# Kernel tuning notes

Measured on AMD Instinct MI355X. Metric: run time of the kernel, lower is better.

The kernel has to match this reference:

```python
import jax, jax.numpy as jnp
from jax import lax

D_MODEL = 1024
BATCH = 8
SEQ = 4096
DEPTH = 1
DEC_BATCH = 8
DEC_SEQ = 32

CHUNK = 64
EPS = 1e-6
GLA_HEADS = 4
GLA_DK = 128
GLA_DV = 256
GLA_RANK = 16
GLA_TAU = 16.0
SWA_HEADS = 16
SWA_KV_HEADS = 2
SWA_HD = 64
SWA_GROUP = SWA_HEADS // SWA_KV_HEADS
WINDOW = 128
WIN_CHUNKS = WINDOW // CHUNK
D_FF = 2816

GLA_QK_W = GLA_HEADS * GLA_DK
GLA_V_W = GLA_HEADS * GLA_DV
SWA_Q_W = SWA_HEADS * SWA_HD
SWA_KV_W = SWA_KV_HEADS * SWA_HD
SPLITS = (GLA_QK_W, GLA_QK_W, GLA_V_W, GLA_V_W, GLA_RANK,
          SWA_Q_W, SWA_KV_W, SWA_KV_W, D_MODEL, D_MODEL)
IN_W = sum(SPLITS)


def rmsnorm(x, g):
    xf = x.astype(jnp.float32)
    y = xf * lax.rsqrt(jnp.mean(xf * xf, axis=-1, keepdims=True) + EPS)
    return (y * g.astype(jnp.float32)).astype(x.dtype)


def half_swiglu(x, norm_g, w_in, w_out):
    h = rmsnorm(x, norm_g)
    gate, up = jnp.split(h @ w_in, 2, axis=-1)
    return x + 0.5 * ((jax.nn.silu(gate) * up) @ w_out)


def in_projection(h, w_in):
    idx, off = [], 0
    for s in SPLITS[:-1]:
        off += s
        idx.append(off)
    return jnp.split(h @ w_in, idx, axis=-1)


def gla_features(q, k, v, glr, w_gate_up, b_gate):
    B, T, _ = q.shape
    def heads(a, d):
        return a.reshape(B, T, GLA_HEADS, d).transpose(0, 2, 1, 3)
    q = heads(q, GLA_DK) * (GLA_DK ** -0.5)
    k = heads(k, GLA_DK)
    v = heads(v, GLA_DV)
    logit = (glr @ w_gate_up + b_gate).astype(jnp.float32)
    log_alpha = heads(jax.nn.log_sigmoid(logit) / GLA_TAU, GLA_DK)
    return q, k, v, log_alpha


def gla_block(S, q, k, v, la):
    q, k, v = (a.astype(jnp.float32) for a in (q, k, v))
    L = q.shape[2]
    b = jnp.cumsum(la, axis=2)
    causal = jnp.arange(L)[:, None] >= jnp.arange(L)[None, :]
    diff = b[:, :, :, None, :] - b[:, :, None, :, :]
    decay = jnp.exp(jnp.where(causal[None, None, :, :, None], diff, -jnp.inf))
    A = jnp.einsum('bhtd,bhsd,bhtsd->bhts', q, k, decay)
    o = A @ v + jnp.einsum('bhtd,bhde->bhte', q * jnp.exp(b), S)
    bL = b[:, :, -1:, :]
    S_new = jnp.exp(bL[:, :, 0, :])[..., None] * S + \
        jnp.einsum('bhsd,bhse->bhde', k * jnp.exp(bL - b), v)
    return S_new, o


def gla_prompt(q, k, v, la):
    B, H, S, _ = q.shape
    nc = S // CHUNK
    def blocks(a):
        return a.reshape(B, H, nc, CHUNK, a.shape[-1]).transpose(2, 0, 1, 3, 4)
    S0 = jnp.zeros((B, H, GLA_DK, GLA_DV), jnp.float32)
    S_fin, o = lax.scan(lambda s, c: gla_block(s, *c), S0,
                        (blocks(q), blocks(k), blocks(v), blocks(la)))
    o = o.transpose(1, 2, 0, 3, 4).reshape(B, H, S, GLA_DV)
    return o, S_fin


def sink_softmax(s, sinks):
    sk = sinks.astype(jnp.float32).reshape(SWA_KV_HEADS, SWA_GROUP)[:, :, None, None]
    m = jnp.maximum(jnp.max(s, axis=-1, keepdims=True), sk)
    p = jnp.exp(s - m)
    return p / (jnp.sum(p, axis=-1, keepdims=True) + jnp.exp(sk - m))


def swa_prompt(q, k, v, sinks):
    B, S, _ = q.shape
    nc = S // CHUNK
    nk = (WIN_CHUNKS + 1) * CHUNK
    pad = WIN_CHUNKS * CHUNK
    q = q.reshape(B, nc, CHUNK, SWA_KV_HEADS, SWA_GROUP, SWA_HD)
    k = k.reshape(B, S, SWA_KV_HEADS, SWA_HD)
    v = v.reshape(B, S, SWA_KV_HEADS, SWA_HD)
    def band(a):
        ap = jnp.pad(a, ((0, 0), (pad, 0), (0, 0), (0, 0)))
        ap = ap.reshape(B, nc + WIN_CHUNKS, CHUNK, SWA_KV_HEADS, SWA_HD)
        return jnp.concatenate([ap[:, i:i + nc] for i in range(WIN_CHUNKS + 1)], axis=2)
    kb, vb = band(k), band(v)
    key_pos = (jnp.arange(nc) * CHUNK)[:, None] - pad + jnp.arange(nk)[None, :]
    valid = key_pos >= 0
    s = jnp.einsum('bcqkgd,bcjkd->bckgqj', q, kb).astype(jnp.float32) * (SWA_HD ** -0.5)
    s = jnp.where(valid[None, :, None, None, None, :], s, -jnp.inf)
    p = sink_softmax(s, sinks)
    o = jnp.einsum('bckgqj,bcjkd->bcqkgd', p.astype(vb.dtype), vb).reshape(B, S, SWA_Q_W)
    return o, k[:, -WINDOW:], v[:, -WINDOW:]


def swa_sample(q, k, v, sinks, cache_k, cache_v):
    B, T, _ = q.shape
    q = q.reshape(B, T, SWA_KV_HEADS, SWA_GROUP, SWA_HD)
    k_all = jnp.concatenate([cache_k.astype(k.dtype), k.reshape(B, T, SWA_KV_HEADS, SWA_HD)], axis=1)
    v_all = jnp.concatenate([cache_v.astype(v.dtype), v.reshape(B, T, SWA_KV_HEADS, SWA_HD)], axis=1)
    s = jnp.einsum('bqkgd,bjkd->bkgqj', q, k_all).astype(jnp.float32) * (SWA_HD ** -0.5)
    p = sink_softmax(s, sinks)
    o = jnp.einsum('bkgqj,bjkd->bqkgd', p.astype(v_all.dtype), v_all).reshape(B, T, SWA_Q_W)
    n = cache_k.shape[1]
    return o, k_all[:, -n:], v_all[:, -n:]


def token_mixing(x, norm_g, w_in, w_gate_up, b_gate, gla_norm_g, sinks,
                 w_br_gla, w_br_swa, w_out, state_gla=None, cache_k=None, cache_v=None):
    B, T, _ = x.shape
    h = rmsnorm(x, norm_g)
    gq, gk, gv, gr, glr, sq, sk, sv, gate_gla, gate_swa = in_projection(h, w_in)
    q, k, v, la = gla_features(gq, gk, gv, glr, w_gate_up, b_gate)
    if state_gla is None:
        o_gla, s_gla = gla_prompt(q, k, v, la)
    else:
        s_gla, o_gla = gla_block(state_gla.astype(jnp.float32), q, k, v, la)
    o_gla = rmsnorm(o_gla, gla_norm_g).astype(h.dtype)
    o_gla = o_gla.transpose(0, 2, 1, 3).reshape(B, T, GLA_V_W) * jax.nn.silu(gr)
    if cache_k is None:
        o_swa, k_keep, v_keep = swa_prompt(sq, sk, sv, sinks)
    else:
        o_swa, k_keep, v_keep = swa_sample(sq, sk, sv, sinks, cache_k, cache_v)
    merged = jax.nn.sigmoid(gate_gla) * (o_gla @ w_br_gla) + jax.nn.sigmoid(gate_swa) * (o_swa @ w_br_swa)
    return x + merged @ w_out, s_gla, k_keep, v_keep


def macaron_layer(x, ffn1, mix, ffn2, state_gla=None, cache_k=None, cache_v=None):
    x = half_swiglu(x, *ffn1)
    x, s_gla, k_keep, v_keep = token_mixing(x, *mix, state_gla=state_gla, cache_k=cache_k, cache_v=cache_v)
    x = half_swiglu(x, *ffn2)
    return x, s_gla, k_keep, v_keep


def setup_inputs(seed: int = 0) -> dict:
    key = jax.random.key(seed)
    ks = jax.random.split(key, 24)
    f32 = jnp.float32
    def nrm(k, shape, scale):
        return jax.random.normal(k, shape, f32) * scale
    L = DEPTH
    return {
        "x_prompt": nrm(ks[0], (BATCH, SEQ, D_MODEL), 1.0),
        "x_sample": nrm(ks[1], (DEC_BATCH, DEC_SEQ, D_MODEL), 1.0),
        "state_gla": nrm(ks[2], (L, DEC_BATCH, GLA_HEADS, GLA_DK, GLA_DV), 1.0),
        "cache_swa_k": nrm(ks[3], (L, DEC_BATCH, WINDOW, SWA_KV_HEADS, SWA_HD), 1.0),
        "cache_swa_v": nrm(ks[4], (L, DEC_BATCH, WINDOW, SWA_KV_HEADS, SWA_HD), 1.0),
        "norm_ffn1": 1.0 + nrm(ks[5], (L, D_MODEL), 0.02),
        "w_ffn1_in": nrm(ks[6], (L, D_MODEL, 2 * D_FF), D_MODEL ** -0.5),
        "w_ffn1_out": nrm(ks[7], (L, D_FF, D_MODEL), D_FF ** -0.5),
        "norm_mix": 1.0 + nrm(ks[8], (L, D_MODEL), 0.02),
        "w_in": nrm(ks[9], (L, D_MODEL, IN_W), D_MODEL ** -0.5),
        "w_gla_gate_up": nrm(ks[10], (L, GLA_RANK, GLA_QK_W), GLA_RANK ** -0.5),
        "b_gla_gate": nrm(ks[11], (L, GLA_QK_W), 0.1),
        "gla_norm": 1.0 + nrm(ks[12], (L, GLA_DV), 0.02),
        "swa_sinks": nrm(ks[13], (L, SWA_HEADS), 0.5),
        "w_branch_gla": nrm(ks[14], (L, GLA_V_W, D_MODEL), GLA_V_W ** -0.5),
        "w_branch_swa": nrm(ks[15], (L, SWA_Q_W, D_MODEL), SWA_Q_W ** -0.5),
        "w_out": nrm(ks[16], (L, D_MODEL, D_MODEL), D_MODEL ** -0.5),
        "norm_ffn2": 1.0 + nrm(ks[17], (L, D_MODEL), 0.02),
        "w_ffn2_in": nrm(ks[18], (L, D_MODEL, 2 * D_FF), D_MODEL ** -0.5),
        "w_ffn2_out": nrm(ks[19], (L, D_FF, D_MODEL), D_FF ** -0.5),
        "norm_final": 1.0 + nrm(ks[20], (D_MODEL,), 0.02),
    }


def reference(x_prompt, x_sample, state_gla, cache_swa_k, cache_swa_v,
              norm_ffn1, w_ffn1_in, w_ffn1_out, norm_mix, w_in, w_gla_gate_up, b_gla_gate,
              gla_norm, swa_sinks, w_branch_gla, w_branch_swa, w_out,
              norm_ffn2, w_ffn2_in, w_ffn2_out, norm_final):
    yp, ys = x_prompt, x_sample
    sg_p, sk_p, sv_p, sg_s, sk_s, sv_s = [], [], [], [], [], []
    for l in range(DEPTH):
        ffn1 = (norm_ffn1[l], w_ffn1_in[l], w_ffn1_out[l])
        mix = (norm_mix[l], w_in[l], w_gla_gate_up[l], b_gla_gate[l], gla_norm[l], swa_sinks[l],
               w_branch_gla[l], w_branch_swa[l], w_out[l])
        ffn2 = (norm_ffn2[l], w_ffn2_in[l], w_ffn2_out[l])
        yp, g_p, k_p, v_p = macaron_layer(yp, ffn1, mix, ffn2)
        ys, g_s, k_s, v_s = macaron_layer(ys, ffn1, mix, ffn2, state_gla[l], cache_swa_k[l], cache_swa_v[l])
        sg_p.append(g_p); sk_p.append(k_p); sv_p.append(v_p)
        sg_s.append(g_s); sk_s.append(k_s); sv_s.append(v_s)
    y_prompt = rmsnorm(yp, norm_final)
    y_sample = rmsnorm(ys, norm_final)
    return (y_prompt, y_sample,
            jnp.stack(sg_p), jnp.stack(sk_p), jnp.stack(sv_p),
            jnp.stack(sg_s), jnp.stack(sk_s), jnp.stack(sv_s))
```

## Files before the change

kernel.hip:

```cpp
#include <hip/hip_runtime.h>
#include <hip/hip_cooperative_groups.h>
#include <cstdio>
#include <cstdint>
namespace cg = cooperative_groups;


constexpr int D = 1024, NB = 8, SEQ = 4096, DEC_T = 32;
constexpr int MP = NB * SEQ, MS = NB * DEC_T, M = MP + MS;
constexpr int FF = 2816;
constexpr int GH = 4, GDK = 128, GDV = 256, GRANK = 16;
constexpr int SH = 16, SKV = 2, SHD = 64, WINDOW = 128;
constexpr float EPS = 1e-6f;
constexpr float LOG2E = 1.4426950408889634f;
constexpr int NA = 18 * 256;
constexpr int NBP = 8 * 256;
constexpr int S_GQ = 0, S_GK = 512, S_GV = 1024, S_GR = 2048, S_GLR = 3072, S_SQ = 3088, S_SK = 4112, S_SV = 4240, S_GG = 4368, S_GS = 5392, IN_W = 6416;

constexpr size_t O_Y = 0;
constexpr size_t O_SGP = (size_t)M * D;
constexpr size_t O_CKP = O_SGP + (size_t)NB * GH * GDK * GDV;
constexpr size_t O_CVP = O_CKP + (size_t)NB * WINDOW * SKV * SHD;
constexpr size_t O_SGS = O_CVP + (size_t)NB * WINDOW * SKV * SHD;
constexpr size_t O_CKS = O_SGS + (size_t)NB * GH * GDK * GDV;
constexpr size_t O_CVS = O_CKS + (size_t)NB * WINDOW * SKV * SHD;
// ... 902 lines not shown
    const char* bQ = (const char*)(a.ws + WS_T0) + ((size_t)row0 * D + h * 128) * 2;
    const char* bK = (const char*)(a.ws + WS_T7) + (size_t)uid * 16384;
    const char* bV = (const char*)(a.ws + WS_T1) + ((size_t)row0 * D + h * 256 + es * 64) * 2;
    const char* bG = (const char*)(a.ws + WS_GDEC) + (size_t)uid * 512;
    const v4u z = {0u, 0u, 0u, 0u};
    R.a = z; if (!SAMP || (tid >> 3) < DEC_T) R.a = *(const v4u*)(bA + O.a);
#pragma unroll
    for (int j = 0; j < 2; ++j) { R.q[j] = z; if (!SAMP || j == 0) R.q[j] = *(const v4u*)(bQ + O.q + j * 65536); }
#pragma unroll
    for (int j = 0; j < 2; ++j) R.kt[j] = *(const v4u*)(bK + O.k + j * 8192);
    R.v = z; if (!SAMP || lane < DEC_T) R.v = *(const v4u*)(bV + O.v);
    R.g4 = *(const f32x4*)(bG + O.g);
}
__device__ __forceinline__ void h2_stage(const H2Regs& R, LAS unsigned char* lds, int tid, int lane, int wave) {
    { const int t = tid >> 3, ch = tid & 7; *(LAS v4u*)(lds + H2_A_OFF + t * H2_A_LD + ch * 16) = R.a; }
#pragma unroll
    for (int j = 0; j < 2; ++j) { const int p = tid + 512 * j; *(LAS v4u*)(lds + H2_Q_OFF + (p >> 4) * H2_Q_LD + (p & 15) * 16) = R.q[j]; *(LAS v4u*)(lds + H2_KT_OFF + (p >> 3) * H2_KT_LD + (p & 7) * 16) = R.kt[j]; }
    { LAS unsigned short* vt = (LAS unsigned short*)(lds + H2_VT_OFF + (wave * 8) * H2_VT_LD + lane * 2); const unsigned w_[4] = {R.v.x, R.v.y, R.v.z, R.v.w};
#pragma unroll
      for (int i = 0; i < 4; ++i) { vt[(2 * i) * (H2_VT_LD / 2)] = (unsigned short)(w_[i] & 0xffffu); vt[(2 * i + 1) * (H2_VT_LD / 2)] = (unsigned short)(w_[i] >> 16); } }
}
template <bool SAMP> __device__ __forceinline__ void g2_item(const Args& a, Frame& F, int bh, int es) {
    const int tid = F.tid, lane = F.lane, wave = F.wave, fr = lane & 15, fq = lane >> 4;
    constexpr int nch = SAMP ? 1 : 64; const int b = bh >> 2, h = bh & 3;
    const int tb = wave >> 1, eb0 = (wave & 1) * 2;
    bf16* OG = (bf16*)(a.ws + WS_T1);
    LAS unsigned char* lds0 = F.lds;
    H2Off OF; OF.a = (unsigned)((tid >> 3) * 512 + (tid & 7) * 16); OF.q = (unsigned)((tid >> 4) * 2048 + (tid & 15) * 16); OF.k = (unsigned)(tid * 16);
    OF.v = (unsigned)(lane * 2048 + wave * 16); OF.g = (unsigned)((16 * wave + 4 * fq) * 4); OF.o = (unsigned)(((tb * 16 + fr) * D + eb0 * 16 + 4 * fq) * 2);
    f32x4 S[4];
#pragma unroll
    for (int eb = 0; eb < 4; ++eb)
#pragma unroll
        for (int r = 0; r < 4; ++r) S[eb][r] = SAMP ? a.in[2][((size_t)bh * 128 + 16 * wave + 4 * fq + r) * 256 + es * 64 + eb * 16 + fr] : 0.f;
    H2Regs R0, R1, R2;
#define H2_LOADC(R, cc) do { const int c_ = (cc) < nch ? (cc) : nch - 1; \
        h2_load<SAMP>(R, a, OF, SAMP ? MP + b * DEC_T : b * SEQ + c_ * 64, SAMP ? NB * 64 * GH + bh : (b * 64 + c_) * GH + h, h, es, tid, lane); } while (0)
#define H2_STEP(R, NXT, cc, PAR) do { \
        const int row0 = SAMP ? MP + b * DEC_T : b * SEQ + (cc) * 64; \
        LAS unsigned char* lds = lds0 + (PAR) * H2_BUF; \
        asm volatile("" : "+v"(R.a), "+v"(R.q[0]), "+v"(R.q[1]), "+v"(R.kt[0]), "+v"(R.kt[1]), "+v"(R.v), "+v"(R.g4)); \
        h2_stage(R, lds, tid, lane, wave); \
        const f32x4 g4 = R.g4; \
        _Pragma("unroll") for (int eb = 0; eb < 4; ++eb) { v2u o; o.x = pk2(S[eb][0], S[eb][1]); o.y = pk2(S[eb][2], S[eb][3]); *(LAS v2u*)(lds + H2_ST_OFF + (eb * 16 + fr) * H2_ST_LD + (16 * wave + 4 * fq) * 2) = o; } \
        LDS_BAR(); \
        if (!SAMP) H2_LOADC(NXT, (cc) + 2); \
        { bf16x8 afr[2], qfr[4], vo[2][2], sf[2][4]; \
          _Pragma("unroll") for (int ks = 0; ks < 2; ++ks) afr[ks] = *(const LAS bf16x8*)(lds + H2_A_OFF + (tb * 16 + fr) * H2_A_LD + ks * 64 + fq * 16); \
          _Pragma("unroll") for (int kd = 0; kd < 4; ++kd) qfr[kd] = *(const LAS bf16x8*)(lds + H2_Q_OFF + (tb * 16 + fr) * H2_Q_LD + kd * 64 + fq * 16); \
          _Pragma("unroll") for (int j = 0; j < 2; ++j) { \
              _Pragma("unroll") for (int ks = 0; ks < 2; ++ks) vo[j][ks] = *(const LAS bf16x8*)(lds + H2_VT_OFF + ((eb0 + j) * 16 + fr) * H2_VT_LD + ks * 64 + fq * 16); \
              _Pragma("unroll") for (int kd = 0; kd < 4; ++kd) sf[j][kd] = *(const LAS bf16x8*)(lds + H2_ST_OFF + ((eb0 + j) * 16 + fr) * H2_ST_LD + kd * 64 + fq * 16); } \
          asm volatile("s_waitcnt lgkmcnt(0)" ::: "memory"); __builtin_amdgcn_sched_barrier(0); \
          f32x4 acc0 = {0.f, 0.f, 0.f, 0.f}, acc1 = {0.f, 0.f, 0.f, 0.f}; \
          _Pragma("unroll") for (int ks = 0; ks < 2; ++ks) { acc0 = __builtin_amdgcn_mfma_f32_16x16x32_bf16(vo[0][ks], afr[ks], acc0, 0, 0, 0); acc1 = __builtin_amdgcn_mfma_f32_16x16x32_bf16(vo[1][ks], afr[ks], acc1, 0, 0, 0); } \
          _Pragma("unroll") for (int kd = 0; kd < 4; ++kd) { acc0 = __builtin_amdgcn_mfma_f32_16x16x32_bf16(sf[0][kd], qfr[kd], acc0, 0, 0, 0); acc1 = __builtin_amdgcn_mfma_f32_16x16x32_bf16(sf[1][kd], qfr[kd], acc1, 0, 0, 0); } \
          __builtin_amdgcn_sched_barrier(0); \
          bf16x8 kfr[2], vb[4][2]; \
          _Pragma("unroll") for (int ks = 0; ks < 2; ++ks) kfr[ks] = *(const LAS bf16x8*)(lds + H2_KT_OFF + (16 * wave + fr) * H2_KT_LD + ks * 64 + fq * 16); \
          _Pragma("unroll") for (int eb = 0; eb < 4; ++eb) _Pragma("unroll") for (int ks = 0; ks < 2; ++ks) vb[eb][ks] = *(const LAS bf16x8*)(lds + H2_VT_OFF + (eb * 16 + fr) * H2_VT_LD + ks * 64 + fq * 16); \
          _Pragma("unroll") for (int eb = 0; eb < 4; ++eb) S[eb] = S[eb] * g4; \
          asm volatile("s_waitcnt lgkmcnt(0)" ::: "memory"); __builtin_amdgcn_sched_barrier(0); \
          _Pragma("unroll") for (int ks = 0; ks < 2; ++ks) _Pragma("unroll") for (int eb = 0; eb < 4; ++eb) S[eb] = __builtin_amdgcn_mfma_f32_16x16x32_bf16(kfr[ks], vb[eb][ks], S[eb], 0, 0, 0); \
          if (!SAMP || tb < 2) { v2u o; o.x = pk2(acc0[0], acc0[1]); o.y = pk2(acc0[2], acc0[3]); *(v2u*)((char*)OG + ((size_t)row0 * D + h * 256 + es * 64) * 2 + OF.o) = o; \
                                 o.x = pk2(acc1[0], acc1[1]); o.y = pk2(acc1[2], acc1[3]); *(v2u*)((char*)OG + ((size_t)row0 * D + h * 256 + es * 64) * 2 + OF.o + 32) = o; } } \
    } while (0)
    H2_LOADC(R0, 0); if (!SAMP) H2_LOADC(R1, 1);
    LDS_BAR();
    if (SAMP) { H2_STEP(R0, R2, 0, 0); }
    else {
        H2_STEP(R0, R2, 0, 0); H2_STEP(R1, R0, 1, 1);
        for (int c = 2; c < 62; c += 6) { H2_STEP(R2, R1, c, 0); H2_STEP(R0, R2, c + 1, 1); H2_STEP(R1, R0, c + 2, 0); H2_STEP(R2, R1, c + 3, 1); H2_STEP(R0, R2, c + 4, 0); H2_STEP(R1, R0, c + 5, 1); }
        H2_STEP(R2, R1, 62, 0); H2_STEP(R0, R2, 63, 1);
    }
#undef H2_STEP
#undef H2_LOADC
    float* so = a.out + (SAMP ? O_SGS : O_SGP);
#pragma unroll
    for (int eb = 0; eb < 4; ++eb)
#pragma unroll
        for (int r = 0; r < 4; ++r) so[((size_t)bh * 128 + 16 * wave + 4 * fq + r) * 256 + es * 64 + eb * 16 + fr] = S[eb][r];
}

template <int NACC> __device__ __forceinline__ void sg_kloop(f32x4 (&c)[NACC], const bf16* ap, const bf16* (&bp)[NACC], int K) {
#pragma unroll 8
    for (int k0 = 0; k0 < K; k0 += 32) {
        const bf16x8 a = *(const bf16x8*)(ap + k0);
#pragma unroll
        for (int i = 0; i < NACC; ++i) { const bf16x8 b = *(const bf16x8*)(bp[i] + k0); c[i] = __builtin_amdgcn_mfma_f32_16x16x32_bf16(b, a, c[i], 0, 0, 0); }
    }
}
__device__ __forceinline__ float sg_rstd(const float* ssqs, int lr, int fq) {
    const f32x4* p = (const f32x4*)(ssqs + (size_t)lr * 64 + fq * 16);
    const f32x4 a = p[0], b = p[1], c = p[2], d = p[3];
    float s = ((a.x + a.y) + (a.z + a.w)) + ((b.x + b.y) + (b.z + b.w)) + ((c.x + c.y) + (c.z + c.w)) + ((d.x + d.y) + (d.z + d.w));
    s += __shfl_xor(s, 16); s += __shfl_xor(s, 32);
    return __builtin_amdgcn_rsqf(s * (1.0f / D) + EPS);
}
__device__ __forceinline__ void sg_swiglu(const Args& a, Frame& F, const bf16* Wt, const float* ssqs) {
    const int gw = F.vcu * NWAVES + F.wave, NGW = F.G * NWAVES, fr = F.lane & 15, fq = F.lane >> 4;
    const bf16* XB = (const bf16*)(a.ws + WS_XB); bf16* ACT = (bf16*)(a.ws + WS_ACT);
    LAS f32x4* xch = (LAS f32x4*)F.lds;
    for (int it = gw; it < 2 * 16 * (FF / 16); it += NGW) {
        const int id = it >> 1, kh = it & 1;
        const int mb = id & 15, jb = id >> 4, g0 = 16 * jb, lr = mb * 16 + fr, m = MP + lr;
        const int grow = 256 * (g0 >> 7) + (g0 & 127);
        const bf16* bp[2] = {Wt + (size_t)(grow + fr) * D + kh * (D / 2) + 8 * fq, Wt + (size_t)(grow + 128 + fr) * D + kh * (D / 2) + 8 * fq};
        f32x4 c[2] = {{0.f, 0.f, 0.f, 0.f}, {0.f, 0.f, 0.f, 0.f}};
        sg_kloop<2>(c, XB + (size_t)m * D + kh * (D / 2) + 8 * fq, bp, D / 2);
        __syncthreads();
        if (kh) { xch[(F.wave >> 1) * 128 + F.lane] = c[0]; xch[(F.wave >> 1) * 128 + 64 + F.lane] = c[1]; }
        __syncthreads();
        if (!kh) {
            c[0] += xch[(F.wave >> 1) * 128 + F.lane]; c[1] += xch[(F.wave >> 1) * 128 + 64 + F.lane];
            const float rs = sg_rstd(ssqs, lr, fq);
            float o[4];
#pragma unroll
            for (int j = 0; j < 4; ++j) o[j] = siluf_(c[0][j] * rs) * (c[1][j] * rs);
            v2u w; w.x = pk2(o[0], o[1]); w.y = pk2(o[2], o[3]);
            *(v2u*)(ACT + (size_t)m * FF + g0 + 4 * fq) = w;
        }
    }
}
__device__ __forceinline__ void sg_resid(const Args& a, Frame& F, const bf16* A, int lda, const bf16* Wt, int K, const float* res_f32, float alpha, float* ssqs_out) {
    const int gw = F.vcu * NWAVES + F.wave, NGW = F.G * NWAVES, fr = F.lane & 15, fq = F.lane >> 4;
    bf16* XB = (bf16*)(a.ws + WS_XB);
    LAS f32x4* xch = (LAS f32x4*)F.lds;
    const int Kh = K >> 1;
    for (int it = gw; it < 2 * 16 * (D / 16); it += NGW) {
        const int id = it >> 1, kh = it & 1;
        const int mb = id & 15, nb = id >> 4, lr = mb * 16 + fr, m = MP + lr, n0 = 16 * nb + 4 * fq;
        const bf16* bp[1] = {Wt + (size_t)(16 * nb + fr) * K + kh * Kh + 8 * fq};
        f32x4 c[1] = {{0.f, 0.f, 0.f, 0.f}};
        sg_kloop<1>(c, A + (size_t)m * lda + kh * Kh + 8 * fq, bp, Kh);
        __syncthreads();
        if (kh) xch[(F.wave >> 1) * 64 + F.lane] = c[0];
        __syncthreads();
        if (!kh) {
            c[0] += xch[(F.wave >> 1) * 64 + F.lane];
            f32x4 r;
            if (res_f32) r = *(const f32x4*)(res_f32 + (size_t)lr * D + n0);
            else { const v2u rb = *(const v2u*)(XB + (size_t)m * D + n0); r = (f32x4){bflo(rb.x), bfhi(rb.x), bflo(rb.y), bfhi(rb.y)}; }
            const f32x4 v = r + c[0] * alpha;
            { v2u w; w.x = pk2(v[0], v[1]); w.y = pk2(v[2], v[3]); *(v2u*)(XB + (size_t)m * D + n0) = w; }
            if (ssqs_out) { float ss = (v[0] * v[0] + v[1] * v[1]) + (v[2] * v[2] + v[3] * v[3]); ss += __shfl_xor(ss, 16); ss += __shfl_xor(ss, 32); if (fq == 0) ssqs_out[(size_t)lr * 64 + nb] = ss; }
        }
    }
}
__device__ __forceinline__ void sg_proj(const Args& a, Frame& F) {
    const int gw = F.vcu * NWAVES + F.wave, NGW = F.G * NWAVES, fr = F.lane & 15, fq = F.lane >> 4;
    unsigned char* ws = a.ws;
    const bf16* XB = (const bf16*)(ws + WS_XB); const bf16* Wt = (const bf16*)(ws + WS_WAT); const float* ssqs = (const float*)(ws + WS_SSQAS);
    const int ntile = 16 * ((NA - 240) / 16);
    LAS f32x4* xch = (LAS f32x4*)F.lds;
    for (int it = gw; it < 2 * ntile; it += NGW) {
        const int id = it >> 1, kh = it & 1;
        const int mb = id & 15, nb = id >> 4, lr = mb * 16 + fr, m = MP + lr, n0 = 16 * nb, nq = n0 + 4 * fq;
        const bf16* bp[1] = {Wt + (size_t)(n0 + fr) * D + kh * (D / 2) + 8 * fq};
        f32x4 c[1] = {{0.f, 0.f, 0.f, 0.f}};
        sg_kloop<1>(c, XB + (size_t)m * D + kh * (D / 2) + 8 * fq, bp, D / 2);
        __syncthreads();
        if (kh) xch[(F.wave >> 1) * 64 + F.lane] = c[0];
        __syncthreads();
        if (kh) continue;
        c[0] += xch[(F.wave >> 1) * 64 + F.lane];
        const float rs = sg_rstd(ssqs, lr, fq);
        f32x4 v = c[0] * rs;
        if (n0 >= 4352) {
            *(f32x4*)((float*)(ws + WS_GLR) + (size_t)m * 16 + 4 * fq) = v;
        } else if (n0 >= 4096) {
            v2u w; w.x = pk2(v[0], v[1]); w.y = pk2(v[2], v[3]);
            *(v2u*)((bf16*)(ws + WS_SKV) + (size_t)m * 256 + (nq - 4096)) = w;
            const int bs = lr >> 5, t = lr & 31;
            *(f32x4*)(a.out + (nq < 4224 ? O_CKS : O_CVS) + ((size_t)(bs * WINDOW + 96 + t)) * 128 + ((nq - 4096) & 127)) = v;
        } else {
            bf16* dst; int col;
            if (n0 < 1024) { dst = (bf16*)(ws + WS_T0); col = nq; if (n0 < 512) v = v * 0.08838834764831845f; }
            else if (n0 < 2048) { dst = (bf16*)(ws + WS_T1); col = nq - 1024; }
            else if (n0 < 3072) { dst = (bf16*)(ws + WS_T2); col = nq - 2048; v = v * (0.125f * LOG2E); }
            else { dst = (bf16*)(ws + WS_T8); col = nq - 3072;
#pragma unroll
                for (int j = 0; j < 4; ++j) v[j] = siluf_(v[j]); }
            v2u w; w.x = pk2(v[0], v[1]); w.y = pk2(v[2], v[3]);
            *(v2u*)(dst + (size_t)m * D + col) = w;
        }
    }
}
__device__ __forceinline__ void sg_gates(const Args& a, Frame& F) {
    const int gw = F.vcu * NWAVES + F.wave, NGW = F.G * NWAVES, fr = F.lane & 15, fq = F.lane >> 4;
    unsigned char* ws = a.ws;
    const bf16* XB = (const bf16*)(ws + WS_XB); const bf16* Wt = (const bf16*)(ws + WS_WBT); const float* ssqs = (const float*)(ws + WS_SSQAS);
    bf16* R = (bf16*)(ws + WS_T0); bf16* SS = (bf16*)(ws + WS_T7);
    LAS f32x4* xch = (LAS f32x4*)F.lds;
    for (int it = gw; it < 2 * 16 * (D / 16); it += NGW) {
        const int id = it >> 1, kh = it & 1;
        const int mb = id & 15, nb = id >> 4, n0 = 16 * nb, lr = mb * 16 + fr, m = MP + lr;
        const int grow = 256 * (n0 >> 7) + (n0 & 127);
        const bf16* bp[2] = {Wt + (size_t)(grow + fr) * D + kh * (D / 2) + 8 * fq, Wt + (size_t)(grow + 128 + fr) * D + kh * (D / 2) + 8 * fq};
        f32x4 c[2] = {{0.f, 0.f, 0.f, 0.f}, {0.f, 0.f, 0.f, 0.f}};
        sg_kloop<2>(c, XB + (size_t)m * D + kh * (D / 2) + 8 * fq, bp, D / 2);
        __syncthreads();
        if (kh) { xch[(F.wave >> 1) * 128 + F.lane] = c[0]; xch[(F.wave >> 1) * 128 + 64 + F.lane] = c[1]; }
        __syncthreads();
        if (kh) continue;
        c[0] += xch[(F.wave >> 1) * 128 + F.lane]; c[1] += xch[(F.wave >> 1) * 128 + 64 + F.lane];
        const float rs = sg_rstd(ssqs, lr, fq);
        float r[4], ss[4];
#pragma unroll
        for (int j = 0; j < 4; ++j) { const float eg = fast_exp(-c[0][j] * rs), es = fast_exp(-c[1][j] * rs); ss[j] = fast_rcp(1.0f + es); r[j] = (1.0f + es) * fast_rcp(1.0f + eg); }
        v2u w; w.x = pk2(r[0], r[1]); w.y = pk2(r[2], r[3]); *(v2u*)(R + (size_t)m * D + n0 + 4 * fq) = w;
        w.x = pk2(ss[0], ss[1]); w.y = pk2(ss[2], ss[3]); *(v2u*)(SS + (size_t)m * D + n0 + 4 * fq) = w;
    }
}
__device__ __forceinline__ void sg_branch(const Args& a, Frame& F) {
    const int gw = F.vcu * NWAVES + F.wave, NGW = F.G * NWAVES, fr = F.lane & 15, fq = F.lane >> 4;
    unsigned char* ws = a.ws;
    const bf16* Wt = (const bf16*)(ws + WS_WBRT);
    const bf16* GG = (const bf16*)(ws + WS_T0); const bf16* GS = (const bf16*)(ws + WS_T7); bf16* O = (bf16*)(ws + WS_T8);
    LAS f32x4* xch = (LAS f32x4*)F.lds;
    for (int it = gw; it < 2 * 16 * (D / 16); it += NGW) {
        const int id = it >> 1, kh = it & 1;
        const int mb = id & 15, nb = id >> 4, m = MP + mb * 16 + fr, n0 = 16 * nb + 4 * fq;
        const bf16* Asrc = (const bf16*)(ws + (kh ? WS_T2 : WS_T1));
        const bf16* bp[1] = {Wt + (size_t)(16 * nb + fr) * (2 * D) + kh * D + 8 * fq};
        f32x4 c[1] = {{0.f, 0.f, 0.f, 0.f}};
        sg_kloop<1>(c, Asrc + (size_t)m * D + 8 * fq, bp, D);
        __syncthreads();
        if (kh) xch[(F.wave >> 1) * 64 + F.lane] = c[0];
        __syncthreads();
        if (!kh) {
            const f32x4 cb = xch[(F.wave >> 1) * 64 + F.lane];
            const v2u g = *(const v2u*)(GG + (size_t)m * D + n0), sv = *(const v2u*)(GS + (size_t)m * D + n0);
            const float rr[4] = {bflo(g.x), bfhi(g.x), bflo(g.y), bfhi(g.y)}, ss[4] = {bflo(sv.x), bfhi(sv.x), bflo(sv.y), bfhi(sv.y)};
            v2u w; w.x = pk2((c[0][0] * rr[0] + cb[0]) * ss[0], (c[0][1] * rr[1] + cb[1]) * ss[1]); w.y = pk2((c[0][2] * rr[2] + cb[2]) * ss[2], (c[0][3] * rr[3] + cb[3]) * ss[3]);
            *(v2u*)(O + (size_t)m * D + n0) = w;
        }
    }
}

template <int K> __device__ __forceinline__ void run_phase(const Args& args, LAS unsigned char* ldsp) {
    Frame F;
    { int t = threadIdx.x; asm volatile("" : "+v"(t)); F.tid = t; }
    F.lds = ldsp; F.lane = F.tid & 63; F.wave = __builtin_amdgcn_readfirstlane(F.tid >> 6);
    F.G = gridDim.x; { const int bx = blockIdx.x; F.vcu = (F.G % 8 == 0) ? (bx % 8) * (F.G / 8) + bx / 8 : bx; }
    F.out = args.out; F.ws = args.ws;
    unsigned char* ws = args.ws;
    const int gw = F.vcu * NWAVES + F.wave, NGW = F.G * NWAVES;
    bf16* XB = (bf16*)(ws + WS_XB); bf16* ACT = (bf16*)(ws + WS_ACT);
    float* X = args.out + O_Y;
    (void)gw; (void)NGW; (void)XB; (void)ACT; (void)X;
    if constexpr (K == 0) { p0_prologue(args, F); }
    if constexpr (K == 1) {
        pg8::Gemm g{XB, XB, (const bf16*)(ws + WS_W1T), D, D, D, 1}; pg8::StaticOrder S; S.init(MP / 256, 2 * FF / 256, 1, F.G, (int)blockIdx.x);
        pg8::EpiSwiglu E{ACT, (const float*)(ws + WS_SSQ0)};
        pg8::gemm_phase<pg8::EpiSwiglu, true>(F.lds, g, S, E);
        sg_swiglu(args, F, (const bf16*)(ws + WS_W1T), (const float*)(ws + WS_SSQ0S));
    }
    if constexpr (K == 2) {
        pg8::Gemm g{ACT, ACT, (const bf16*)(ws + WS_W1OT), FF, FF, FF, 1}; pg8::StaticOrder S; S.init(MP / 256, D / 256, 1, F.G, (int)blockIdx.x);
        pg8::EpiResid<true> E{nullptr, XB, (float*)(ws + WS_SSQA), 0.5f};
        pg8::gemm_phase<pg8::EpiResid<true>, true>(F.lds, g, S, E);
        sg_resid(args, F, ACT, FF, (const bf16*)(ws + WS_W1OT), FF, nullptr, 0.5f, (float*)(ws + WS_SSQAS));
    }
    if constexpr (K == 3) {
        pg8::Gemm g{XB, XB, (const bf16*)(ws + WS_WAT), D, D, D, 1}; pg8::StaticOrder S; S.init(MP / 256, NA / 256, 1, F.G, (int)blockIdx.x);
        pg8::EpiProjA E{(bf16*)(ws + WS_T0), (bf16*)(ws + WS_T1), (bf16*)(ws + WS_T2), (bf16*)(ws + WS_T8), (bf16*)(ws + WS_SKV), (float*)(ws + WS_GLR), args.out, (const float*)(ws + WS_SSQA)};
        pg8::gemm_phase<pg8::EpiProjA, true>(F.lds, g, S, E);
        sg_proj(args, F);
    }
    if constexpr (K == 4) {
#define G1_SEQ(u) ((u) < NB * 64 * GH ? (u) >> 8 : NB + (((u) - NB * 64 * GH) >> 2))
#define G1_CHK(u) ((u) < NB * 64 * GH ? ((u) >> 2) & 63 : 0)
        const int hh = F.vcu & 3, dcol = F.tid & 127;
        float w[16];
#pragma unroll
        for (int r = 0; r < 16; ++r) w[r] = args.in[10][r * 512 + hh * 128 + dcol];
        const float bias = args.in[11][hh * 128 + dcol];
        G1Regs RA, RB;
        int u = F.vcu;
        if (u < NUNIT_G) g1_load(RA, args, G1_SEQ(u), G1_CHK(u), hh, F.tid);
        while (u < NUNIT_G) {
            const int u1 = u + F.G; if (u1 < NUNIT_G) g1_load(RB, args, G1_SEQ(u1), G1_CHK(u1), hh, F.tid);
            g1_compute(RA, w, bias, args, F, G1_SEQ(u), G1_CHK(u), hh);
            if (u1 >= NUNIT_G) break;
            const int u2 = u1 + F.G; if (u2 < NUNIT_G) g1_load(RA, args, G1_SEQ(u2), G1_CHK(u2), hh, F.tid);
            g1_compute(RB, w, bias, args, F, G1_SEQ(u1), G1_CHK(u1), hh);
            u = u2;
        }
#undef G1_SEQ
#undef G1_CHK
    }
    if constexpr (K == 5) {
        const int nh = F.G >> 1;
        constexpr int NSWA_P = NB * 64 * SKV, NSWA_S = NB * SKV;
        if ((F.vcu & 1) == 0) {
            for (int it = F.vcu >> 1; it < NB * GH * 4; it += nh) { g2_item<false>(args, F, it >> 2, it & 3); g2_item<true>(args, F, it >> 2, it & 3); }
        } else {
            for (int us = F.vcu >> 1; us < NSWA_S; us += nh) swa_unit(args, F, NB + (us >> 1), 0, us & 1);
        }
    }
    if constexpr (K == 12) {
        constexpr int NSWA_P = NB * 64 * SKV;
        unsigned* qhead = (unsigned*)(ws + WS_CTL) + 12288;
        volatile LAS unsigned* qslot = (volatile LAS unsigned*)(F.lds + MISC_OFF) + 16;
        unsigned t0 = 0, t1 = 0;
        if (F.tid == 0) { t0 = __hip_atomic_fetch_add(qhead, 1u, __ATOMIC_RELAXED, __HIP_MEMORY_SCOPE_AGENT); t1 = __hip_atomic_fetch_add(qhead, 1u, __ATOMIC_RELAXED, __HIP_MEMORY_SCOPE_AGENT); qslot[0] = t0; qslot[1] = t1; }
        __syncthreads();
        int u = (int)qslot[0], u1 = (int)qslot[1];
        SwaRegs RA, RB;
        if (u < NSWA_P) swa_p_load(RA, args, u, F.tid);
        while (u < NSWA_P) {
            unsigned tn = 0;
            if (F.tid == 0) tn = __hip_atomic_fetch_add(qhead, 1u, __ATOMIC_RELAXED, __HIP_MEMORY_SCOPE_AGENT);
            if (u1 < NSWA_P) swa_p_load(RB, args, u1, F.tid);
            swa_p_compute(RA, args, F, u);
            if (F.tid == 0) qslot[2] = tn;
            LDS_BAR();
// ... 133 lines not shown
```

Before: 2.021 ms.

## Register-block sample-path GEMMs and split K across waves with LDS reduction

The small-M sample-path GEMMs (swiglu, resid, proj, gates, branch) now give each wave a multi-tile register block (4x2 or 2x2 MFMA tiles) instead of one 16x16 tile. This reuses each loaded A and B fragment across several MFMAs and cuts the global load traffic per FLOP. Resid, gates and branch also split K across all 8 waves of a block and reduce the partials through LDS, so each block owns one output tile instead of waves pairing on K-halves. The cost is higher register pressure, more LDS traffic and reduction work, and fewer work items, which may leave some CUs idle.

```diff
diff --git a/kernel.hip b/kernel.hip
--- a/kernel.hip
+++ b/kernel.hip
@@ -1008,12 +1008,18 @@
         for (int r = 0; r < 4; ++r) so[((size_t)bh * 128 + 16 * wave + 4 * fq + r) * 256 + es * 64 + eb * 16 + fr] = S[eb][r];
 }
 
-template <int NACC> __device__ __forceinline__ void sg_kloop(f32x4 (&c)[NACC], const bf16* ap, const bf16* (&bp)[NACC], int K) {
-#pragma unroll 8
+template <int RM, int RN> __device__ __forceinline__ void sg_kloop2(f32x4 (&c)[RM][RN], const bf16* ap, int arow16, const bf16* (&bp)[RN], int K) {
+#pragma unroll 4
     for (int k0 = 0; k0 < K; k0 += 32) {
-        const bf16x8 a = *(const bf16x8*)(ap + k0);
-#pragma unroll
-        for (int i = 0; i < NACC; ++i) { const bf16x8 b = *(const bf16x8*)(bp[i] + k0); c[i] = __builtin_amdgcn_mfma_f32_16x16x32_bf16(b, a, c[i], 0, 0, 0); }
+        bf16x8 av[RM], bv[RN];
+#pragma unroll
+        for (int r = 0; r < RM; ++r) av[r] = *(const bf16x8*)(ap + (size_t)r * arow16 + k0);
+#pragma unroll
+        for (int n = 0; n < RN; ++n) bv[n] = *(const bf16x8*)(bp[n] + k0);
+#pragma unroll
+        for (int r = 0; r < RM; ++r)
+#pragma unroll
+            for (int n = 0; n < RN; ++n) c[r][n] = __builtin_amdgcn_mfma_f32_16x16x32_bf16(bv[n], av[r], c[r][n], 0, 0, 0);
     }
 }
 __device__ __forceinline__ float sg_rstd(const float* ssqs, int lr, int fq) {
@@ -1027,47 +1033,58 @@
     const int gw = F.vcu * NWAVES + F.wave, NGW = F.G * NWAVES, fr = F.lane & 15, fq = F.lane >> 4;
     const bf16* XB = (const bf16*)(a.ws + WS_XB); bf16* ACT = (bf16*)(a.ws + WS_ACT);
     LAS f32x4* xch = (LAS f32x4*)F.lds;
-    for (int it = gw; it < 2 * 16 * (FF / 16); it += NGW) {
-        const int id = it >> 1, kh = it & 1;
-        const int mb = id & 15, jb = id >> 4, g0 = 16 * jb, lr = mb * 16 + fr, m = MP + lr;
+    for (int it = gw; it < 2 * 4 * (FF / 16); it += NGW) {
+        const int id = it >> 1, kh = it & 1, mq = id & 3, jb = id >> 2, g0 = 16 * jb;
         const int grow = 256 * (g0 >> 7) + (g0 & 127);
         const bf16* bp[2] = {Wt + (size_t)(grow + fr) * D + kh * (D / 2) + 8 * fq, Wt + (size_t)(grow + 128 + fr) * D + kh * (D / 2) + 8 * fq};
-        f32x4 c[2] = {{0.f, 0.f, 0.f, 0.f}, {0.f, 0.f, 0.f, 0.f}};
-        sg_kloop<2>(c, XB + (size_t)m * D + kh * (D / 2) + 8 * fq, bp, D / 2);
+        f32x4 c[4][2];
+#pragma unroll
+        for (int r = 0; r < 4; ++r) { c[r][0] = (f32x4){0.f, 0.f, 0.f, 0.f}; c[r][1] = (f32x4){0.f, 0.f, 0.f, 0.f}; }
+        sg_kloop2<4, 2>(c, XB + (size_t)(MP + mq * 64 + fr) * D + kh * (D / 2) + 8 * fq, 16 * D, bp, D / 2);
         __syncthreads();
-        if (kh) { xch[(F.wave >> 1) * 128 + F.lane] = c[0]; xch[(F.wave >> 1) * 128 + 64 + F.lane] = c[1]; }
+        if (kh) {
+#pragma unroll
+            for (int r = 0; r < 4; ++r) { xch[((F.wave >> 1) * 8 + 2 * r) * 64 + F.lane] = c[r][0]; xch[((F.wave >> 1) * 8 + 2 * r + 1) * 64 + F.lane] = c[r][1]; }
+        }
         __syncthreads();
         if (!kh) {
-            c[0] += xch[(F.wave >> 1) * 128 + F.lane]; c[1] += xch[(F.wave >> 1) * 128 + 64 + F.lane];
-            const float rs = sg_rstd(ssqs, lr, fq);
-            float o[4];
-#pragma unroll
-            for (int j = 0; j < 4; ++j) o[j] = siluf_(c[0][j] * rs) * (c[1][j] * rs);
-            v2u w; w.x = pk2(o[0], o[1]); w.y = pk2(o[2], o[3]);
-            *(v2u*)(ACT + (size_t)m * FF + g0 + 4 * fq) = w;
+#pragma unroll
+            for (int r = 0; r < 4; ++r) {
+                const int lr = mq * 64 + r * 16 + fr, m = MP + lr;
+                const f32x4 g = c[r][0] + xch[((F.wave >> 1) * 8 + 2 * r) * 64 + F.lane], up = c[r][1] + xch[((F.wave >> 1) * 8 + 2 * r + 1) * 64 + F.lane];
+                const float rs = sg_rstd(ssqs, lr, fq);
+                float o[4];
+#pragma unroll
+                for (int j = 0; j < 4; ++j) o[j] = siluf_(g[j] * rs) * (up[j] * rs);
+                v2u w; w.x = pk2(o[0], o[1]); w.y = pk2(o[2], o[3]);
+                *(v2u*)(ACT + (size_t)m * FF + g0 + 4 * fq) = w;
+            }
         }
     }
 }
 __device__ __forceinline__ void sg_resid(const Args& a, Frame& F, const bf16* A, int lda, const bf16* Wt, int K, const float* res_f32, float alpha, float* ssqs_out) {
-    const int gw = F.vcu * NWAVES + F.wave, NGW = F.G * NWAVES, fr = F.lane & 15, fq = F.lane >> 4;
+    const int fr = F.lane & 15, fq = F.lane >> 4;
     bf16* XB = (bf16*)(a.ws + WS_XB);
     LAS f32x4* xch = (LAS f32x4*)F.lds;
-    const int Kh = K >> 1;
-    for (int it = gw; it < 2 * 16 * (D / 16); it += NGW) {
-        const int id = it >> 1, kh = it & 1;
-        const int mb = id & 15, nb = id >> 4, lr = mb * 16 + fr, m = MP + lr, n0 = 16 * nb + 4 * fq;
-        const bf16* bp[1] = {Wt + (size_t)(16 * nb + fr) * K + kh * Kh + 8 * fq};
-        f32x4 c[1] = {{0.f, 0.f, 0.f, 0.f}};
-        sg_kloop<1>(c, A + (size_t)m * lda + kh * Kh + 8 * fq, bp, Kh);
+    const int Ks = K >> 3, ks = F.wave * Ks;
+    for (int u = F.vcu; u < 8 * (D / 32); u += F.G) {
+        const int mp = u & 7, np = u >> 3;
+        const bf16* bp[2] = {Wt + (size_t)(32 * np + fr) * K + ks + 8 * fq, Wt + (size_t)(32 * np + 16 + fr) * K + ks + 8 * fq};
+        f32x4 c[2][2] = {{{0.f, 0.f, 0.f, 0.f}, {0.f, 0.f, 0.f, 0.f}}, {{0.f, 0.f, 0.f, 0.f}, {0.f, 0.f, 0.f, 0.f}}};
+        sg_kloop2<2, 2>(c, A + (size_t)(MP + mp * 32 + fr) * lda + ks + 8 * fq, 16 * lda, bp, Ks);
         __syncthreads();
-        if (kh) xch[(F.wave >> 1) * 64 + F.lane] = c[0];
+#pragma unroll
+        for (int r = 0; r < 2; ++r) { xch[(F.wave * 4 + 2 * r) * 64 + F.lane] = c[r][0]; xch[(F.wave * 4 + 2 * r + 1) * 64 + F.lane] = c[r][1]; }
         __syncthreads();
-        if (!kh) {
-            c[0] += xch[(F.wave >> 1) * 64 + F.lane];
-            f32x4 r;
-            if (res_f32) r = *(const f32x4*)(res_f32 + (size_t)lr * D + n0);
-            else { const v2u rb = *(const v2u*)(XB + (size_t)m * D + n0); r = (f32x4){bflo(rb.x), bfhi(rb.x), bflo(rb.y), bfhi(rb.y)}; }
-            const f32x4 v = r + c[0] * alpha;
+        if (F.wave < 4) {
+            f32x4 s = xch[F.wave * 64 + F.lane];
+#pragma unroll
+            for (int q = 1; q < 8; ++q) s += xch[(q * 4 + F.wave) * 64 + F.lane];
+            const int r = F.wave >> 1, nb = 2 * np + (F.wave & 1), lr = mp * 32 + r * 16 + fr, m = MP + lr, n0 = 16 * nb + 4 * fq;
+            f32x4 rr;
+            if (res_f32) rr = *(const f32x4*)(res_f32 + (size_t)lr * D + n0);
+            else { const v2u rb = *(const v2u*)(XB + (size_t)m * D + n0); rr = (f32x4){bflo(rb.x), bfhi(rb.x), bflo(rb.y), bfhi(rb.y)}; }
+            const f32x4 v = rr + s * alpha;
             { v2u w; w.x = pk2(v[0], v[1]); w.y = pk2(v[2], v[3]); *(v2u*)(XB + (size_t)m * D + n0) = w; }
             if (ssqs_out) { float ss = (v[0] * v[0] + v[1] * v[1]) + (v[2] * v[2] + v[3] * v[3]); ss += __shfl_xor(ss, 16); ss += __shfl_xor(ss, 32); if (fq == 0) ssqs_out[(size_t)lr * 64 + nb] = ss; }
         }
@@ -1077,88 +1094,111 @@
     const int gw = F.vcu * NWAVES + F.wave, NGW = F.G * NWAVES, fr = F.lane & 15, fq = F.lane >> 4;
     unsigned char* ws = a.ws;
     const bf16* XB = (const bf16*)(ws + WS_XB); const bf16* Wt = (const bf16*)(ws + WS_WAT); const float* ssqs = (const float*)(ws + WS_SSQAS);
-    const int ntile = 16 * ((NA - 240) / 16);
+    constexpr int NBLK = (NA - 240) / 16, NPAIR = (NBLK + 1) / 2;
     LAS f32x4* xch = (LAS f32x4*)F.lds;
-    for (int it = gw; it < 2 * ntile; it += NGW) {
-        const int id = it >> 1, kh = it & 1;
-        const int mb = id & 15, nb = id >> 4, lr = mb * 16 + fr, m = MP + lr, n0 = 16 * nb, nq = n0 + 4 * fq;
-        const bf16* bp[1] = {Wt + (size_t)(n0 + fr) * D + kh * (D / 2) + 8 * fq};
-        f32x4 c[1] = {{0.f, 0.f, 0.f, 0.f}};
-        sg_kloop<1>(c, XB + (size_t)m * D + kh * (D / 2) + 8 * fq, bp, D / 2);
+    for (int it = gw; it < 2 * 4 * NPAIR; it += NGW) {
+        const int id = it >> 1, kh = it & 1, mq = id & 3, jp = id >> 2;
+        const bf16* bp[2] = {Wt + (size_t)(32 * jp + fr) * D + kh * (D / 2) + 8 * fq, Wt + (size_t)(32 * jp + 16 + fr) * D + kh * (D / 2) + 8 * fq};
+        f32x4 c[4][2];
+#pragma unroll
+        for (int r = 0; r < 4; ++r) { c[r][0] = (f32x4){0.f, 0.f, 0.f, 0.f}; c[r][1] = (f32x4){0.f, 0.f, 0.f, 0.f}; }
+        sg_kloop2<4, 2>(c, XB + (size_t)(MP + mq * 64 + fr) * D + kh * (D / 2) + 8 * fq, 16 * D, bp, D / 2);
         __syncthreads();
-        if (kh) xch[(F.wave >> 1) * 64 + F.lane] = c[0];
+        if (kh) {
+#pragma unroll
+            for (int r = 0; r < 4; ++r) { xch[((F.wave >> 1) * 8 + 2 * r) * 64 + F.lane] = c[r][0]; xch[((F.wave >> 1) * 8 + 2 * r + 1) * 64 + F.lane] = c[r][1]; }
+        }
         __syncthreads();
         if (kh) continue;
-        c[0] += xch[(F.wave >> 1) * 64 + F.lane];
-        const float rs = sg_rstd(ssqs, lr, fq);
-        f32x4 v = c[0] * rs;
-        if (n0 >= 4352) {
-            *(f32x4*)((float*)(ws + WS_GLR) + (size_t)m * 16 + 4 * fq) = v;
-        } else if (n0 >= 4096) {
-            v2u w; w.x = pk2(v[0], v[1]); w.y = pk2(v[2], v[3]);
-            *(v2u*)((bf16*)(ws + WS_SKV) + (size_t)m * 256 + (nq - 4096)) = w;
-            const int bs = lr >> 5, t = lr & 31;
-            *(f32x4*)(a.out + (nq < 4224 ? O_CKS : O_CVS) + ((size_t)(bs * WINDOW + 96 + t)) * 128 + ((nq - 4096) & 127)) = v;
-        } else {
-            bf16* dst; int col;
-            if (n0 < 1024) { dst = (bf16*)(ws + WS_T0); col = nq; if (n0 < 512) v = v * 0.08838834764831845f; }
-            else if (n0 < 2048) { dst = (bf16*)(ws + WS_T1); col = nq - 1024; }
-            else if (n0 < 3072) { dst = (bf16*)(ws + WS_T2); col = nq - 2048; v = v * (0.125f * LOG2E); }
-            else { dst = (bf16*)(ws + WS_T8); col = nq - 3072;
-#pragma unroll
-                for (int j = 0; j < 4; ++j) v[j] = siluf_(v[j]); }
-            v2u w; w.x = pk2(v[0], v[1]); w.y = pk2(v[2], v[3]);
-            *(v2u*)(dst + (size_t)m * D + col) = w;
+#pragma unroll
+        for (int r = 0; r < 4; ++r) {
+            const int lr = mq * 64 + r * 16 + fr, m = MP + lr;
+            const float rs = sg_rstd(ssqs, lr, fq);
+#pragma unroll
+            for (int n = 0; n < 2; ++n) {
+                const int n0 = 32 * jp + 16 * n, nq = n0 + 4 * fq;
+                if (n0 >= 16 * NBLK) continue;
+                f32x4 v = (c[r][n] + xch[((F.wave >> 1) * 8 + 2 * r + n) * 64 + F.lane]) * rs;
+                if (n0 >= 4352) {
+                    *(f32x4*)((float*)(ws + WS_GLR) + (size_t)m * 16 + 4 * fq) = v;
+                } else if (n0 >= 4096) {
+                    v2u w; w.x = pk2(v[0], v[1]); w.y = pk2(v[2], v[3]);
+                    *(v2u*)((bf16*)(ws + WS_SKV) + (size_t)m * 256 + (nq - 4096)) = w;
+                    const int bs = lr >> 5, t = lr & 31;
+                    *(f32x4*)(a.out + (nq < 4224 ? O_CKS : O_CVS) + ((size_t)(bs * WINDOW + 96 + t)) * 128 + ((nq - 4096) & 127)) = v;
+                } else {
+                    bf16* dst; int col;
+                    if (n0 < 1024) { dst = (bf16*)(ws + WS_T0); col = nq; if (n0 < 512) v = v * 0.08838834764831845f; }
+                    else if (n0 < 2048) { dst = (bf16*)(ws + WS_T1); col = nq - 1024; }
+                    else if (n0 < 3072) { dst = (bf16*)(ws + WS_T2); col = nq - 2048; v = v * (0.125f * LOG2E); }
+                    else { dst = (bf16*)(ws + WS_T8); col = nq - 3072;
+#pragma unroll
+                        for (int j = 0; j < 4; ++j) v[j] = siluf_(v[j]); }
+                    v2u w; w.x = pk2(v[0], v[1]); w.y = pk2(v[2], v[3]);
+                    *(v2u*)(dst + (size_t)m * D + col) = w;
+                }
+            }
         }
     }
 }
 __device__ __forceinline__ void sg_gates(const Args& a, Frame& F) {
-    const int gw = F.vcu * NWAVES + F.wave, NGW = F.G * NWAVES, fr = F.lane & 15, fq = F.lane >> 4;
+    const int fr = F.lane & 15, fq = F.lane >> 4;
     unsigned char* ws = a.ws;
     const bf16* XB = (const bf16*)(ws + WS_XB); const bf16* Wt = (const bf16*)(ws + WS_WBT); const float* ssqs = (const float*)(ws + WS_SSQAS);
     bf16* R = (bf16*)(ws + WS_T0); bf16* SS = (bf16*)(ws + WS_T7);
     LAS f32x4* xch = (LAS f32x4*)F.lds;
-    for (int it = gw; it < 2 * 16 * (D / 16); it += NGW) {
-        const int id = it >> 1, kh = it & 1;
-        const int mb = id & 15, nb = id >> 4, n0 = 16 * nb, lr = mb * 16 + fr, m = MP + lr;
+    const int ks = F.wave * (D / 8);
+    for (int u = F.vcu; u < 4 * (D / 16); u += F.G) {
+        const int mq = u & 3, nb = u >> 2, n0 = 16 * nb;
         const int grow = 256 * (n0 >> 7) + (n0 & 127);
-        const bf16* bp[2] = {Wt + (size_t)(grow + fr) * D + kh * (D / 2) + 8 * fq, Wt + (size_t)(grow + 128 + fr) * D + kh * (D / 2) + 8 * fq};
-        f32x4 c[2] = {{0.f, 0.f, 0.f, 0.f}, {0.f, 0.f, 0.f, 0.f}};
-        sg_kloop<2>(c, XB + (size_t)m * D + kh * (D / 2) + 8 * fq, bp, D / 2);
+        const bf16* bp[2] = {Wt + (size_t)(grow + fr) * D + ks + 8 * fq, Wt + (size_t)(grow + 128 + fr) * D + ks + 8 * fq};
+        f32x4 c[4][2];
+#pragma unroll
+        for (int r = 0; r < 4; ++r) { c[r][0] = (f32x4){0.f, 0.f, 0.f, 0.f}; c[r][1] = (f32x4){0.f, 0.f, 0.f, 0.f}; }
+        sg_kloop2<4, 2>(c, XB + (size_t)(MP + mq * 64 + fr) * D + ks + 8 * fq, 16 * D, bp, D / 8);
         __syncthreads();
-        if (kh) { xch[(F.wave >> 1) * 128 + F.lane] = c[0]; xch[(F.wave >> 1) * 128 + 64 + F.lane] = c[1]; }
+#pragma unroll
+        for (int r = 0; r < 4; ++r) { xch[(F.wave * 8 + 2 * r) * 64 + F.lane] = c[r][0]; xch[(F.wave * 8 + 2 * r + 1) * 64 + F.lane] = c[r][1]; }
         __syncthreads();
-        if (kh) continue;
-        c[0] += xch[(F.wave >> 1) * 128 + F.lane]; c[1] += xch[(F.wave >> 1) * 128 + 64 + F.lane];
-        const float rs = sg_rstd(ssqs, lr, fq);
-        float r[4], ss[4];
-#pragma unroll
-        for (int j = 0; j < 4; ++j) { const float eg = fast_exp(-c[0][j] * rs), es = fast_exp(-c[1][j] * rs); ss[j] = fast_rcp(1.0f + es); r[j] = (1.0f + es) * fast_rcp(1.0f + eg); }
-        v2u w; w.x = pk2(r[0], r[1]); w.y = pk2(r[2], r[3]); *(v2u*)(R + (size_t)m * D + n0 + 4 * fq) = w;
-        w.x = pk2(ss[0], ss[1]); w.y = pk2(ss[2], ss[3]); *(v2u*)(SS + (size_t)m * D + n0 + 4 * fq) = w;
+        if (F.wave < 4) {
+            f32x4 cg = xch[(2 * F.wave) * 64 + F.lane], cs = xch[(2 * F.wave + 1) * 64 + F.lane];
+#pragma unroll
+            for (int q = 1; q < 8; ++q) { cg += xch[(q * 8 + 2 * F.wave) * 64 + F.lane]; cs += xch[(q * 8 + 2 * F.wave + 1) * 64 + F.lane]; }
+            const int lr = mq * 64 + F.wave * 16 + fr, m = MP + lr;
+            const float rs = sg_rstd(ssqs, lr, fq);
+            float r[4], ss[4];
+#pragma unroll
+            for (int j = 0; j < 4; ++j) { const float eg = fast_exp(-cg[j] * rs), es = fast_exp(-cs[j] * rs); ss[j] = fast_rcp(1.0f + es); r[j] = (1.0f + es) * fast_rcp(1.0f + eg); }
+            v2u w; w.x = pk2(r[0], r[1]); w.y = pk2(r[2], r[3]); *(v2u*)(R + (size_t)m * D + n0 + 4 * fq) = w;
+            w.x = pk2(ss[0], ss[1]); w.y = pk2(ss[2], ss[3]); *(v2u*)(SS + (size_t)m * D + n0 + 4 * fq) = w;
+        }
     }
 }
 __device__ __forceinline__ void sg_branch(const Args& a, Frame& F) {
-    const int gw = F.vcu * NWAVES + F.wave, NGW = F.G * NWAVES, fr = F.lane & 15, fq = F.lane >> 4;
+    const int fr = F.lane & 15, fq = F.lane >> 4;
     unsigned char* ws = a.ws;
     const bf16* Wt = (const bf16*)(ws + WS_WBRT);
     const bf16* GG = (const bf16*)(ws + WS_T0); const bf16* GS = (const bf16*)(ws + WS_T7); bf16* O = (bf16*)(ws + WS_T8);
     LAS f32x4* xch = (LAS f32x4*)F.lds;
-    for (int it = gw; it < 2 * 16 * (D / 16); it += NGW) {
-        const int id = it >> 1, kh = it & 1;
-        const int mb = id & 15, nb = id >> 4, m = MP + mb * 16 + fr, n0 = 16 * nb + 4 * fq;
-        const bf16* Asrc = (const bf16*)(ws + (kh ? WS_T2 : WS_T1));
-        const bf16* bp[1] = {Wt + (size_t)(16 * nb + fr) * (2 * D) + kh * D + 8 * fq};
-        f32x4 c[1] = {{0.f, 0.f, 0.f, 0.f}};
-        sg_kloop<1>(c, Asrc + (size_t)m * D + 8 * fq, bp, D);
+    const int half = F.wave >> 2, kq = (F.wave & 3) * (D / 4);
+    const bf16* Asrc = (const bf16*)(ws + (half ? WS_T2 : WS_T1));
+    for (int u = F.vcu; u < 8 * (D / 32); u += F.G) {
+        const int mp = u & 7, np = u >> 3;
+        const bf16* bp[2] = {Wt + (size_t)(32 * np + fr) * (2 * D) + half * D + kq + 8 * fq, Wt + (size_t)(32 * np + 16 + fr) * (2 * D) + half * D + kq + 8 * fq};
+        f32x4 c[2][2] = {{{0.f, 0.f, 0.f, 0.f}, {0.f, 0.f, 0.f, 0.f}}, {{0.f, 0.f, 0.f, 0.f}, {0.f, 0.f, 0.f, 0.f}}};
+        sg_kloop2<2, 2>(c, Asrc + (size_t)(MP + mp * 32 + fr) * D + kq + 8 * fq, 16 * D, bp, D / 4);
         __syncthreads();
-        if (kh) xch[(F.wave >> 1) * 64 + F.lane] = c[0];
+#pragma unroll
+        for (int r = 0; r < 2; ++r) { xch[(F.wave * 4 + 2 * r) * 64 + F.lane] = c[r][0]; xch[(F.wave * 4 + 2 * r + 1) * 64 + F.lane] = c[r][1]; }
         __syncthreads();
-        if (!kh) {
-            const f32x4 cb = xch[(F.wave >> 1) * 64 + F.lane];
+        if (F.wave < 4) {
+            f32x4 ca = xch[F.wave * 64 + F.lane], cb = xch[(16 + F.wave) * 64 + F.lane];
+#pragma unroll
+            for (int q = 1; q < 4; ++q) { ca += xch[(q * 4 + F.wave) * 64 + F.lane]; cb += xch[((4 + q) * 4 + F.wave) * 64 + F.lane]; }
+            const int r = F.wave >> 1, m = MP + mp * 32 + r * 16 + fr, n0 = 16 * (2 * np + (F.wave & 1)) + 4 * fq;
             const v2u g = *(const v2u*)(GG + (size_t)m * D + n0), sv = *(const v2u*)(GS + (size_t)m * D + n0);
             const float rr[4] = {bflo(g.x), bfhi(g.x), bflo(g.y), bfhi(g.y)}, ss[4] = {bflo(sv.x), bfhi(sv.x), bflo(sv.y), bfhi(sv.y)};
-            v2u w; w.x = pk2((c[0][0] * rr[0] + cb[0]) * ss[0], (c[0][1] * rr[1] + cb[1]) * ss[1]); w.y = pk2((c[0][2] * rr[2] + cb[2]) * ss[2], (c[0][3] * rr[3] + cb[3]) * ss[3]);
+            v2u w; w.x = pk2((ca[0] * rr[0] + cb[0]) * ss[0], (ca[1] * rr[1] + cb[1]) * ss[1]); w.y = pk2((ca[2] * rr[2] + cb[2]) * ss[2], (ca[3] * rr[3] + cb[3]) * ss[3]);
             *(v2u*)(O + (size_t)m * D + n0) = w;
         }
     }
```

Result: faster. 1.950 ms (-3.5%).
